# Kernel optimization log

Measured on AMD Instinct MI355X. Metric: run time of the kernel, lower is better.

Reference implementation:

```python
"""One inference step of a hybrid diffusion / flow-matching backbone (4 interleaved layers).

Layer i uses token mixer (i mod 2): 0 = differential attention, 1 = multi-head latent attention.
Each layer is one gated mixer sub-layer with sandwich RMSNorm and adaLN modulation.

Inputs:
  x_prompt      (BATCH, SEQ, D_MODEL)            context tokens of new requests (group i)
  x_sample      (DEC_BATCH, DEC_SEQ, D_MODEL)    noisy latent grid tokens (group ii)
  cache_diff_k  (DEC_BATCH, N_DIFF, PAST_LEN, DA_HEADS, 2, DA_DH)  context keys, diff-attn layers
  cache_diff_v  (DEC_BATCH, N_DIFF, PAST_LEN, DA_HEADS, DA_DV)     context values, diff-attn layers
  cache_mla_ckv (DEC_BATCH, N_MLA, PAST_LEN, MLA_KV_LORA)          compressed context KV latents
  cache_mla_kpe (DEC_BATCH, N_MLA, PAST_LEN, MLA_ROPE)             decoupled context keys (no position)
  c             (DEC_BATCH, D_MODEL)  conditioning of latent requests
  c_ctx         (D_MODEL,)            learned constant conditioning of context tokens
  then weights (layer-stacked).
Output tuple:
  (y_prompt (BATCH, SEQ, D_MODEL), y_sample (DEC_BATCH, DEC_SEQ, D_MODEL),
   state_diff_k (BATCH, N_DIFF, SEQ, DA_HEADS, 2, DA_DH), state_diff_v (BATCH, N_DIFF, SEQ, DA_HEADS, DA_DV),
   state_mla_ckv (BATCH, N_MLA, SEQ, MLA_KV_LORA), state_mla_kpe (BATCH, N_MLA, SEQ, MLA_ROPE))
with N_DIFF = ceil(DEPTH/2), N_MLA = floor(DEPTH/2).
"""
import math
import jax, jax.numpy as jnp
from jax import lax

D_MODEL = 1024
BATCH = 16
SEQ = 256
DEPTH = 4
DEC_BATCH = 4
DEC_SEQ = 1024
PAST_LEN = 256

GRID_W = 64
N_MIXERS = 2
MIX_WIDTH = D_MODEL
DA_HEADS = 8
DA_DH = 64
DA_DV = 2 * DA_DH
DA_IN = 2 * DA_HEADS * 2 * DA_DH + DA_HEADS * DA_DV + MIX_WIDTH
MLA_HEADS = 8
MLA_Q_LORA = 384
MLA_KV_LORA = 256
MLA_NOPE = 128
MLA_ROPE = 64
MLA_DV = 128
MLA_IN = MLA_Q_LORA + MLA_KV_LORA + MLA_ROPE + MIX_WIDTH
ROPE_THETA = 10000.0
NORM_EPS = 1e-6
Q_BLOCK = 128


F32 = jnp.float32


def rmsnorm(x, g):
    xf = x.astype(F32)
    y = xf * lax.rsqrt(jnp.mean(xf * xf, axis=-1, keepdims=True) + NORM_EPS)
    return (y * g.astype(F32)).astype(x.dtype)


def axial_rope(n_tokens, dim):
    rows = n_tokens // GRID_W
    row = jnp.repeat(jnp.arange(rows), GRID_W).astype(F32)
    col = jnp.tile(jnp.arange(GRID_W), rows).astype(F32)
    n_freq = dim // 4
    inv = ROPE_THETA ** (-jnp.arange(n_freq, dtype=F32) / n_freq)
    ang = jnp.concatenate([row[:, None] * inv, col[:, None] * inv], axis=-1)
    return jnp.cos(ang), jnp.sin(ang)


def apply_rope(x, cos, sin):
    shape = (cos.shape[0],) + (1,) * (x.ndim - 3) + (cos.shape[-1],)
    cos = cos.reshape(shape)
    sin = sin.reshape(shape)
    xf = x.astype(F32)
    half = x.shape[-1] // 2
    x1, x2 = xf[..., :half], xf[..., half:]
    out = jnp.concatenate([x1 * cos - x2 * sin, x1 * sin + x2 * cos], axis=-1)
    return out.astype(x.dtype)


def ada_mod(cond, w, b):
    m = jax.nn.silu(cond) @ w + b
    if m.ndim == 2:
        m = m[:, None, :]
    shift, scale, gate = jnp.split(m, 3, axis=-1)
    return shift, scale, gate


def map_query_blocks(fn, q):
    b, s = q.shape[0], q.shape[1]
    if s % Q_BLOCK != 0 or s <= Q_BLOCK:
        return fn(q)
    nb = s // Q_BLOCK
    qb = jnp.swapaxes(q.reshape((b, nb, Q_BLOCK) + q.shape[2:]), 0, 1)
    out = jnp.swapaxes(lax.map(fn, qb), 0, 1)
    return out.reshape((b, s) + out.shape[3:])


def diff_project(h, w_in):
    b, s = h.shape[:2]
    proj = h @ w_in
    nq = DA_HEADS * 2 * DA_DH
    q, k, v, gate = jnp.split(proj, [nq, 2 * nq, 2 * nq + DA_HEADS * DA_DV], axis=-1)
    q = q.reshape(b, s, DA_HEADS, 2, DA_DH)
    k = k.reshape(b, s, DA_HEADS, 2, DA_DH)
    v = v.reshape(b, s, DA_HEADS, DA_DV)
    return q, k, v, gate


def diff_attend(q, k, v, gate, lam, lam_init, g_sub):
    scale = DA_DH ** -0.5

    def block(qb):
        s = jnp.einsum('bqhcd,bkhcd->bhcqk', qb, k, preferred_element_type=F32) * scale
        p = jax.nn.softmax(s, axis=-1)
        w = p[:, :, 0] - lam * p[:, :, 1]
        return jnp.einsum('bhqk,bkhe->bqhe', w.astype(v.dtype), v)

    o = map_query_blocks(block, q)
    o = rmsnorm(o, g_sub) * (1.0 - lam_init)
    b, sq = o.shape[:2]
    return o.reshape(b, sq, MIX_WIDTH) * jax.nn.silu(gate)


def mla_project(h, w_in, g_qa, w_qb, g_kva):
    b, s = h.shape[:2]
    proj = h @ w_in
    q_a, kv_a, k_pe, gate = jnp.split(
        proj, [MLA_Q_LORA, MLA_Q_LORA + MLA_KV_LORA, MLA_Q_LORA + MLA_KV_LORA + MLA_ROPE], axis=-1)
    q = (rmsnorm(q_a, g_qa) @ w_qb).reshape(b, s, MLA_HEADS, MLA_NOPE + MLA_ROPE)
    c_kv = rmsnorm(kv_a, g_kva)
    return q, c_kv, k_pe, gate


def mla_rope(q, k_pe, cos, sin):
    q_pe = apply_rope(q[..., MLA_NOPE:], cos, sin)
    q = jnp.concatenate([q[..., :MLA_NOPE], q_pe], axis=-1)
    return q, apply_rope(k_pe, cos, sin)


def mla_attend(q, c_kv, k_pe, gate, w_kvb):
    b, sk = c_kv.shape[:2]
    kv = (c_kv @ w_kvb).reshape(b, sk, MLA_HEADS, MLA_NOPE + MLA_DV)
    k_nope, v = kv[..., :MLA_NOPE], kv[..., MLA_NOPE:]
    k = jnp.concatenate(
        [k_nope, jnp.broadcast_to(k_pe[:, :, None, :], (b, sk, MLA_HEADS, MLA_ROPE))], axis=-1)
    scale = (MLA_NOPE + MLA_ROPE) ** -0.5

    def block(qb):
        s = jnp.einsum('bqhd,bkhd->bhqk', qb, k, preferred_element_type=F32) * scale
        p = jax.nn.softmax(s, axis=-1)
        return jnp.einsum('bhqk,bkhe->bqhe', p.astype(v.dtype), v)

    o = map_query_blocks(block, q)
    sq = o.shape[1]
    return o.reshape(b, sq, MIX_WIDTH) * jax.nn.silu(gate)


def setup_inputs(seed: int = 0) -> dict:
    key = jax.random.key(seed)
    ks = iter(jax.random.split(key, 32))
    n_diff = (DEPTH + 1) // 2
    n_mla = DEPTH // 2

    def nrm(shape, scale=1.0):
        return jax.random.normal(next(ks), shape, F32) * scale

    def gain(shape):
        return 1.0 + nrm(shape, 0.05)

    return {
        'x_prompt': nrm((BATCH, SEQ, D_MODEL)),
        'x_sample': nrm((DEC_BATCH, DEC_SEQ, D_MODEL)),
        'cache_diff_k': nrm((DEC_BATCH, n_diff, PAST_LEN, DA_HEADS, 2, DA_DH)),
        'cache_diff_v': nrm((DEC_BATCH, n_diff, PAST_LEN, DA_HEADS, DA_DV)),
        'cache_mla_ckv': nrm((DEC_BATCH, n_mla, PAST_LEN, MLA_KV_LORA)),
        'cache_mla_kpe': nrm((DEC_BATCH, n_mla, PAST_LEN, MLA_ROPE)),
        'c': nrm((DEC_BATCH, D_MODEL)),
        'c_ctx': nrm((D_MODEL,)),
        'w_ada': nrm((DEPTH, D_MODEL, 3 * D_MODEL), 0.5 * D_MODEL ** -0.5),
        'b_ada': nrm((DEPTH, 3 * D_MODEL), 0.01),
        'g_pre': gain((DEPTH, D_MODEL)),
        'g_post': gain((DEPTH, D_MODEL)),
        'w_out': nrm((DEPTH, MIX_WIDTH, D_MODEL), MIX_WIDTH ** -0.5),
        'da_w_in': nrm((n_diff, D_MODEL, DA_IN), D_MODEL ** -0.5),
        'da_lam_q1': nrm((n_diff, DA_DH), 0.1),
        'da_lam_k1': nrm((n_diff, DA_DH), 0.1),
        'da_lam_q2': nrm((n_diff, DA_DH), 0.1),
        'da_lam_k2': nrm((n_diff, DA_DH), 0.1),
        'da_g_sub': gain((n_diff, DA_DV)),
        'mla_w_in': nrm((n_mla, D_MODEL, MLA_IN), D_MODEL ** -0.5),
        'mla_g_qa': gain((n_mla, MLA_Q_LORA)),
        'mla_w_qb': nrm((n_mla, MLA_Q_LORA, MLA_HEADS * (MLA_NOPE + MLA_ROPE)), MLA_Q_LORA ** -0.5),
        'mla_g_kva': gain((n_mla, MLA_KV_LORA)),
        'mla_w_kvb': nrm((n_mla, MLA_KV_LORA, MLA_HEADS * (MLA_NOPE + MLA_DV)), MLA_KV_LORA ** -0.5),
    }


def reference(x_prompt, x_sample, cache_diff_k, cache_diff_v, cache_mla_ckv, cache_mla_kpe,
              c, c_ctx, w_ada, b_ada, g_pre, g_post, w_out,
              da_w_in, da_lam_q1, da_lam_k1, da_lam_q2, da_lam_k2, da_g_sub,
              mla_w_in, mla_g_qa, mla_w_qb, mla_g_kva, mla_w_kvb):
    x_ctx = x_prompt
    x_lat = x_sample
    s_lat = x_lat.shape[1]
    rope_da = axial_rope(s_lat, DA_DH)
    rope_mla = axial_rope(s_lat, MLA_ROPE)
    st_dk, st_dv, st_ckv, st_kpe = [], [], [], []

    for i in range(DEPTH):
        j = i // N_MIXERS
        kind = i % N_MIXERS
        sh_c, sc_c, gt_c = ada_mod(c_ctx, w_ada[i], b_ada[i])
        sh_l, sc_l, gt_l = ada_mod(c, w_ada[i], b_ada[i])
        hc = rmsnorm(x_ctx, g_pre[i]) * (1.0 + sc_c) + sh_c
        hl = rmsnorm(x_lat, g_pre[i]) * (1.0 + sc_l) + sh_l

        if kind == 0:
            lam_init = 0.8 - 0.6 * math.exp(-0.3 * i)
            lam = (jnp.exp(jnp.sum(da_lam_q1[j].astype(F32) * da_lam_k1[j].astype(F32)))
                   - jnp.exp(jnp.sum(da_lam_q2[j].astype(F32) * da_lam_k2[j].astype(F32)))
                   + lam_init)
            qc, kc, vc, gc = diff_project(hc, da_w_in[j])
            st_dk.append(kc)
            st_dv.append(vc)
            oc = diff_attend(qc, kc, vc, gc, lam, lam_init, da_g_sub[j])
            ql, kl, vl, gl = diff_project(hl, da_w_in[j])
            ql = apply_rope(ql, *rope_da)
            kl = apply_rope(kl, *rope_da)
            kl = jnp.concatenate([kl, cache_diff_k[:, j]], axis=1)
            vl = jnp.concatenate([vl, cache_diff_v[:, j]], axis=1)
            ol = diff_attend(ql, kl, vl, gl, lam, lam_init, da_g_sub[j])
        else:
            qc, ckv_c, kpe_c, gc = mla_project(hc, mla_w_in[j], mla_g_qa[j], mla_w_qb[j], mla_g_kva[j])
            st_ckv.append(ckv_c)
            st_kpe.append(kpe_c)
            oc = mla_attend(qc, ckv_c, kpe_c, gc, mla_w_kvb[j])
            ql, ckv_l, kpe_l, gl = mla_project(hl, mla_w_in[j], mla_g_qa[j], mla_w_qb[j], mla_g_kva[j])
            ql, kpe_l = mla_rope(ql, kpe_l, *rope_mla)
            ckv_all = jnp.concatenate([ckv_l, cache_mla_ckv[:, j]], axis=1)
            kpe_all = jnp.concatenate([kpe_l, cache_mla_kpe[:, j]], axis=1)
            ol = mla_attend(ql, ckv_all, kpe_all, gl, mla_w_kvb[j])

        x_ctx = x_ctx + gt_c * rmsnorm(oc @ w_out[i], g_post[i])
        x_lat = x_lat + gt_l * rmsnorm(ol @ w_out[i], g_post[i])

    state_diff_k = jnp.stack(st_dk, axis=1)
    state_diff_v = jnp.stack(st_dv, axis=1)
    state_mla_ckv = jnp.stack(st_ckv, axis=1)
    state_mla_kpe = jnp.stack(st_kpe, axis=1)
    return (x_ctx, x_lat, state_diff_k, state_diff_v, state_mla_ckv, state_mla_kpe)
```

## Files before the change

kernel.hip:

```cpp
#include <hip/hip_runtime.h>
#include <hip/hip_cooperative_groups.h>
#include <cstdio>
namespace cg = cooperative_groups;

#ifndef MULTI_LAUNCH
#define MULTI_LAUNCH 0
#endif

typedef unsigned short u16;
typedef __attribute__((ext_vector_type(8))) short bf16x8;
typedef __attribute__((ext_vector_type(4))) float f32x4;
typedef __attribute__((ext_vector_type(4))) unsigned u32x4;
typedef __attribute__((ext_vector_type(2))) unsigned u32x2;

#define DEVI __device__ __forceinline__

struct Params {
  const float* in[24];
  float* out;
  unsigned char* ws;
  int ph_lo, ph_hi;
};

constexpr size_t MBy = 1u << 20;
// ... 37 lines not shown
constexpr float LOG2E = 1.4426950408889634f;

enum { I_XP = 0, I_XS, I_CDK, I_CDV, I_CCKV, I_CKPE, I_C, I_CCTX, I_WADA, I_BADA, I_GPRE, I_GPOST, I_WOUT,
       I_DAWIN, I_LQ1, I_LK1, I_LQ2, I_LK2, I_GSUB, I_MWIN, I_GQA, I_WQB, I_GKVA, I_WKVB };

DEVI int tidx() { int t = threadIdx.x; asm volatile("" : "+v"(t)); return t; }
DEVI u16 f2bf(float f) {
  unsigned u = __float_as_uint(f);
  u += 0x7fffu + ((u >> 16) & 1u);
  return (u16)(u >> 16);
}
typedef __attribute__((ext_vector_type(2))) float f32x2_t;
typedef __attribute__((ext_vector_type(2))) __bf16 bf16x2_t;
DEVI unsigned pk2(float a, float b) {
  f32x2_t v = {a, b};
  bf16x2_t r = __builtin_convertvector(v, bf16x2_t);
  return __builtin_bit_cast(unsigned, r);
}
DEVI float bf2f(unsigned v) { return __uint_as_float(v << 16); }
DEVI void st_bf4(u16* p, f32x4 v) {
  uint2 u; u.x = pk2(v[0], v[1]); u.y = pk2(v[2], v[3]);
  *(uint2*)p = u;
}
DEVI void st_f4(float* p, f32x4 v) { *(float4*)p = make_float4(v[0], v[1], v[2], v[3]); }
DEVI f32x4 mfma16(bf16x8 a, bf16x8 b, f32x4 c) { return __builtin_amdgcn_mfma_f32_16x16x32_bf16(a, b, c, 0, 0, 0); }
DEVI float silu(float x) { return x * __builtin_amdgcn_rcpf(1.f + __builtin_amdgcn_exp2f(-1.4426950408889634f * x)); }
DEVI float xshfl(float v, int m) { return __shfl_xor(v, m, 64); }

DEVI void rope4(f32x4& x1, f32x4& x2, const float* cs, const float* sn) {
  float4 c = *(const float4*)cs; float4 s = *(const float4*)sn;
  f32x4 a = x1, b = x2;
  x1[0] = a[0] * c.x - b[0] * s.x; x2[0] = a[0] * s.x + b[0] * c.x;
  x1[1] = a[1] * c.y - b[1] * s.y; x2[1] = a[1] * s.y + b[1] * c.y;
  x1[2] = a[2] * c.z - b[2] * s.z; x2[2] = a[2] * s.z + b[2] * c.z;
  x1[3] = a[3] * c.w - b[3] * s.w; x2[3] = a[3] * s.w + b[3] * c.w;
}

constexpr int LDT = 64;
constexpr int TILE_ELEMS = 128 * LDT;
constexpr int SMEM_BYTES = (256 + 128) * 64 * 2;

template <bool SWAP>
DEVI void gemm_core(const u16* __restrict__ A, int lda, const u16* __restrict__ B, int ldb, int K,
                    int m0, int n0, u16* smem, f32x4 (&acc)[8][4]) {
  const int tid = tidx(), lane = tid & 63, w = tid >> 6;
  const int wm = w >> 1, wn = w & 1;
  const int g = lane >> 4, li = lane & 15;
  u16* As = smem;
  u16* Bs = smem + 256 * 64;
  const int lr = tid >> 3, lc = (tid & 7) * 8;
  const u16* ap = A + (size_t)(m0 + lr) * lda + lc;
  const u16* bp = B + (size_t)(n0 + lr) * ldb + lc;
  const int wsw = (((tid & 7) ^ (lr & 7)) * 8);
  u16* sa = As + lr * 64 + wsw;
  u16* sb = Bs + lr * 64 + wsw;
  const int rs0 = ((g ^ (li & 7)) * 8), rs1 = (((4 + g) ^ (li & 7)) * 8);
  const u16* Ard = As + (wm * 128 + li) * 64;
  const u16* Brd = Bs + (wn * 64 + li) * 64;
  u32x4 ra[8], rb[4];
#define GLOAD(KT_) { const int k0_ = (KT_) << 6; \
    _Pragma("unroll") for (int i = 0; i < 8; ++i) ra[i] = *(const u32x4*)(ap + (size_t)i * 32 * lda + k0_); \
    _Pragma("unroll") for (int i = 0; i < 4; ++i) rb[i] = *(const u32x4*)(bp + (size_t)i * 32 * ldb + k0_); }
#define SSTORE() { _Pragma("unroll") for (int i = 0; i < 8; ++i) *(u32x4*)(sa + 32 * i * 64) = ra[i]; \
// ... 76 lines not shown
        if (!isLat) {
          const int s = sb + r0;
          float* sv = P.out + OUT_SV + ((size_t)((b * 2 + j) * 256 + s)) * 1024 + col;
#pragma unroll
          for (int jj = 0; jj < 4; ++jj) sv[(size_t)jj * 1024] = acc[mt][nt][jj];
          st_bf4(vtc + ((size_t)((b * 8 + h) * 128 + e)) * 256 + s, acc[mt][nt]);
        } else {
          const int t = tb + r0;
          st_bf4(vtl + ((size_t)((bl * 8 + h) * 128 + e)) * 1280 + t, acc[mt][nt]);
        }
      }
    }
  } else {
    const float qs = 0.125f * LOG2E;
#pragma unroll
    for (int mt = 0; mt < 8; ++mt) {
      const int rl = mt * 16 + li, row = mb + rl;
      if (region <= 1 && isLat) {
        const int t = tb + rl;
#pragma unroll
        for (int nt = 0; nt < 2; ++nt)
          rope4(acc[mt][nt], acc[mt][nt + 2], ropeC + t * 32 + nt * 16 + g * 4, ropeS + t * 32 + nt * 16 + g * 4);
      }
#pragma unroll
      for (int nt = 0; nt < 4; ++nt) {
        const int col = nb + nt * 16 + g * 4;
        f32x4 v = acc[mt][nt];
        if (region == 0) {
          v *= qs;
          st_bf4((u16*)(P.ws + WS_Q) + (size_t)row * 1024 + col, v);
        } else if (region == 1) {
          const int c2 = col - 1024;
          if (!isLat) {
            st_f4(P.out + OUT_SK + ((size_t)((b * 2 + j) * 256 + sb + rl)) * 1024 + c2, v);
            st_bf4((u16*)(P.ws + WS_CTXK) + (size_t)row * 1024 + c2, v);
          } else {
            st_bf4((u16*)(P.ws + WS_KDLAT) + (size_t)j * KDLAT_J + ((size_t)(bl * 1280 + tb + rl)) * 1024 + c2, v);
          }
        } else {
#pragma unroll
          for (int jj = 0; jj < 4; ++jj) v[jj] = silu(v[jj]);
          st_bf4((u16*)(P.ws + WS_G) + (size_t)row * 1024 + (col - 3072), v);
        }
      }
    }
  }
}

DEVI void tile_mla_in(const Params& P, int j, int tile, u16* smem) {
  int tm_, tn_; patch_tile(xcd_remap(tile, 448), 14, 7, tm_, tn_);
  const int m0 = tm_ * 256, n0 = tn_ * 128;
  const u16* A = (const u16*)(P.ws + WS_H);
  const u16* B = (const u16*)(P.ws + WS_WMLAIN) + (size_t)j * 1792 * 1024;
  f32x4 acc[8][4];
  zero_acc(acc);
  gemm_core<true>(A, 1024, B, 1024, 1024, m0, n0, smem, acc);

  const int lane = tidx() & 63, w = tidx() >> 6, wm = w >> 1, wn = w & 1, g = lane >> 4, li = lane & 15;
  const int mb = m0 + wm * 128, nb = n0 + wn * 64;
  const bool isLat = mb >= 4096;
  const int b = mb >> 8, sb = mb & 255, bl = (mb - 4096) >> 10, tb = (mb - 4096) & 1023;
  const float* ropeC = (const float*)(P.ws + WS_ROPE);
  const float* ropeS = ropeC + 1024 * 32;
  if (nb >= 1728) return;
#pragma unroll
  for (int mt = 0; mt < 8; ++mt) {
    const int rl = mt * 16 + li, row = mb + rl;
    if (nb < 640) {
      float ss = 0.f;
#pragma unroll
      for (int nt = 0; nt < 4; ++nt)
#pragma unroll
        for (int jj = 0; jj < 4; ++jj) ss += acc[mt][nt][jj] * acc[mt][nt][jj];
      ss += xshfl(ss, 16);
      ss += xshfl(ss, 32);
      if (nb < 384) {
        if (g == 0) ((float*)(P.ws + WS_SSQQ))[row * 8 + (nb >> 6)] = ss;
#pragma unroll
        for (int nt = 0; nt < 4; ++nt)
          st_bf4((u16*)(P.ws + WS_QA) + (size_t)row * 384 + nb + nt * 16 + g * 4, acc[mt][nt]);
      } else {
        if (g == 0) ((float*)(P.ws + WS_SSQKV))[row * 4 + ((nb - 384) >> 6)] = ss;
        const int arow = isLat ? (4096 + bl * 1280 + tb + rl) : row;
#pragma unroll
        for (int nt = 0; nt < 4; ++nt) {
          const int c2 = nb - 384 + nt * 16 + g * 4;
          st_bf4((u16*)(P.ws + WS_CKVA) + (size_t)j * CKVA_J + (size_t)arow * 256 + c2, acc[mt][nt]);
          if (!isLat) st_f4((float*)(P.ws + WS_KVRAW) + (size_t)row * 256 + c2, acc[mt][nt]);
        }
      }
    } else if (nb == 640) {
      if (isLat) {
        const int t = tb + rl;
#pragma unroll
        for (int nt = 0; nt < 2; ++nt)
          rope4(acc[mt][nt], acc[mt][nt + 2], ropeC + t * 32 + nt * 16 + g * 4, ropeS + t * 32 + nt * 16 + g * 4);
      }
#pragma unroll
      for (int nt = 0; nt < 4; ++nt) {
        const int d = nt * 16 + g * 4;
        if (!isLat) {
          st_f4(P.out + OUT_KPE + ((size_t)((b * 2 + j) * 256 + sb + rl)) * 64 + d, acc[mt][nt]);
          u16* kd = (u16*)(P.ws + WS_CTXK) + ((size_t)(b * 8) * 256 + sb + rl) * 192 + 128 + d;
#pragma unroll
          for (int h = 0; h < 8; ++h) st_bf4(kd + (size_t)h * 256 * 192, acc[mt][nt]);
        } else {
          u16* kd = (u16*)(P.ws + WS_KMLAT) + (size_t)j * KMLAT_J + ((size_t)(bl * 8) * 1280 + tb + rl) * 192 + 128 + d;
#pragma unroll
          for (int h = 0; h < 8; ++h) st_bf4(kd + (size_t)h * 1280 * 192, acc[mt][nt]);
        }
      }
    } else {
#pragma unroll
      for (int nt = 0; nt < 4; ++nt) {
        f32x4 v = acc[mt][nt];
#pragma unroll
        for (int jj = 0; jj < 4; ++jj) v[jj] = silu(v[jj]);
        st_bf4((u16*)(P.ws + WS_G) + (size_t)row * 1024 + (nb - 704 + nt * 16 + g * 4), v);
      }
    }
  }
}

DEVI void tile_qb(const Params& P, int j, int tile, u16* smem) {
  int tm_, tn_; patch_tile(xcd_remap(tile, 384), 12, 6, tm_, tn_);
  const int m0 = tm_ * 256, n0 = tn_ * 128;
  const u16* A = (const u16*)(P.ws + WS_QA);
  const u16* B = (const u16*)(P.ws + WS_WQB) + (size_t)j * 1536 * 384;
  f32x4 acc[8][4];
  zero_acc(acc);
  gemm_core<true>(A, 384, B, 384, 384, m0, n0, smem, acc);
  const int lane = tidx() & 63, w = tidx() >> 6, wm = w >> 1, wn = w & 1, g = lane >> 4, li = lane & 15;
  const int mb = m0 + wm * 128, nb = n0 + wn * 64;
  const bool isLat = mb >= 4096;
  const int tb = (mb - 4096) & 1023;
  const float* ropeC = (const float*)(P.ws + WS_ROPE);
  const float* ropeS = ropeC + 1024 * 32;
  const float* ssq = (const float*)(P.ws + WS_SSQQ);
  const bool isRope = (nb % 192) == 128;
  const float qs = 0.07216878364870322f * LOG2E;
#pragma unroll
  for (int mt = 0; mt < 8; ++mt) {
    const int rl = mt * 16 + li, row = mb + rl;
    float ss = 0.f;
#pragma unroll
    for (int i = 0; i < 6; ++i) ss += ssq[row * 8 + i];
    const float r = rsqrtf(ss * (1.f / 384.f) + EPS) * qs;
    if (isRope && isLat) {
      const int t = tb + rl;
#pragma unroll
      for (int nt = 0; nt < 2; ++nt)
        rope4(acc[mt][nt], acc[mt][nt + 2], ropeC + t * 32 + nt * 16 + g * 4, ropeS + t * 32 + nt * 16 + g * 4);
    }
#pragma unroll
    for (int nt = 0; nt < 4; ++nt) {
      f32x4 v = acc[mt][nt] * r;
      st_bf4((u16*)(P.ws + WS_Q) + (size_t)row * 1536 + nb + nt * 16 + g * 4, v);
    }
  }
}

DEVI void tile_kvb(const Params& P, int j, int tile, u16* smem) {
  int tm_, tn_; patch_tile(xcd_remap(tile, 576), 16, 8, tm_, tn_);
  const int m0 = tm_ * 256, n0 = tn_ * 128;
  const bool tileLat = m0 >= 4096;
  const bool fresh = !tileLat || ((m0 - 4096) % 1280) < 1024;
  const u16* A = (const u16*)(P.ws + WS_CKVA) + (size_t)j * CKVA_J;
  const u16* B = (const u16*)(P.ws + (fresh ? WS_WKVBG : WS_WKVB)) + (size_t)j * 2048 * 256;
  const bool isV = (n0 >> 7) & 1;
  const int h = n0 >> 8;
  f32x4 acc[8][4];
  zero_acc(acc);
  if (isV) gemm_core<false>(A, 256, B, 256, 256, m0, n0, smem, acc);
  else gemm_core<true>(A, 256, B, 256, 256, m0, n0, smem, acc);
  const int lane = tidx() & 63, w = tidx() >> 6, wm = w >> 1, wn = w & 1, g = lane >> 4, li = lane & 15;
  const int mb = m0 + wm * 128;
  int b, keyb, Sk, tokb;
  u16 *Kd, *Vd;
  if (!tileLat) {
    b = mb >> 8; keyb = mb & 255; Sk = 256; tokb = mb;
    Kd = (u16*)(P.ws + WS_CTXK); Vd = (u16*)(P.ws + WS_VTCTX);
  } else {
    const int r2 = mb - 4096;
    b = r2 / 1280; keyb = r2 % 1280; Sk = 1280; tokb = 4096 + b * 1024 + keyb;
    Kd = (u16*)(P.ws + WS_KMLAT) + (size_t)j * KMLAT_J; Vd = (u16*)(P.ws + WS_VTLATM);
  }
  const float* ssq = (const float*)(P.ws + WS_SSQKV);
  if (!isV) {
#pragma unroll
    for (int mt = 0; mt < 8; ++mt) {
      const int rl = mt * 16 + li;
      float r = 1.f;
      if (fresh) {
        const float4 s4 = *(const float4*)(ssq + (size_t)(tokb + rl) * 4);
        r = rsqrtf((s4.x + s4.y + s4.z + s4.w) * (1.f / 256.f) + EPS);
      }
#pragma unroll
      for (int nt = 0; nt < 4; ++nt) {
        const int dd = wn * 64 + nt * 16 + g * 4;
        st_bf4(Kd + ((size_t)((b * 8 + h) * Sk + keyb + rl)) * 192 + dd, acc[mt][nt] * r);
      }
    }
  } else {
#pragma unroll
    for (int mt = 0; mt < 8; ++mt) {
      const int r0 = mt * 16 + g * 4;
      f32x4 rr = {1.f, 1.f, 1.f, 1.f};
      if (fresh) {
#pragma unroll
        for (int jj = 0; jj < 4; ++jj) {
          const float4 s4 = *(const float4*)(ssq + (size_t)(tokb + r0 + jj) * 4);
          rr[jj] = rsqrtf((s4.x + s4.y + s4.z + s4.w) * (1.f / 256.f) + EPS);
        }
      }
#pragma unroll
      for (int nt = 0; nt < 4; ++nt) {
        const int e = wn * 64 + nt * 16 + li;
        st_bf4(Vd + ((size_t)((b * 8 + h) * 128 + e)) * Sk + keyb + r0, acc[mt][nt] * rr);
      }
    }
  }
}

DEVI void tile_out(const Params& P, int layer, int tile, u16* smem) {
  int tm_, tn_; patch_tile(xcd_remap(tile, 256), 8, 8, tm_, tn_);
  const int m0 = tm_ * 256, n0 = tn_ * 128;
  const u16* A = (const u16*)(P.ws + WS_O);
  const u16* B = (const u16*)(P.ws + WS_WOUT) + (size_t)layer * 1024 * 1024;
  f32x4 acc[8][4];
  zero_acc(acc);
  gemm_core<true>(A, 1024, B, 1024, 1024, m0, n0, smem, acc);
  const int lane = tidx() & 63, w = tidx() >> 6, wm = w >> 1, wn = w & 1, g = lane >> 4, li = lane & 15;
  const int mb = m0 + wm * 128, nb = n0 + wn * 64;
  float* T = (float*)(P.ws + WS_T);
#pragma unroll
  for (int mt = 0; mt < 8; ++mt)
#pragma unroll
    for (int nt = 0; nt < 4; ++nt)
      st_f4(T + (size_t)(mb + mt * 16 + li) * 1024 + nb + nt * 16 + g * 4, acc[mt][nt]);
}

template <bool DIFF>
DEVI void attn_item(const Params& P, const u16* __restrict__ Qb, int ldq, int qrow0,
                    const u16* __restrict__ Kb, int ldk, const u16* __restrict__ Vt, int Sk,
                    int h, float lam, float lam_init, const float* gsub, u16* smem) {
  constexpr int KW = DIFF ? 128 : 192;
  constexpr int KLD = KW + 16;
  constexpr int NKK = DIFF ? 2 : 6;
  constexpr int KT = DIFF ? 64 : 32;
  constexpr int NS = KT / 16;
  constexpr int NU = KT / 32;
  constexpr int KCH = KW / 8;
  constexpr int NKL = (KT * KCH) / 256;
  constexpr int VCH = KT / 8;
  constexpr int NVL = (128 * VCH) / 256;
  constexpr int VLD = KT + 8;
  u16* Ks = smem;
  u16* Vs = smem + KT * KLD;
  const int tid = tidx(), lane = tid & 63, w = tid >> 6, g = lane >> 4, li = lane & 15;

  bf16x8 qf[2][NKK];
#pragma unroll
  for (int s = 0; s < 2; ++s) {
    const int qrow = DIFF ? (qrow0 + w * 16 + li) : (qrow0 + w * 32 + s * 16 + li);
    const int qcol = DIFF ? (h * 128 + s * 64) : (h * 192);
#pragma unroll
    for (int kk = 0; kk < NKK; ++kk)
      qf[s][kk] = *(const bf16x8*)(Qb + (size_t)qrow * ldq + qcol + kk * 32 + g * 8);
  }
  f32x4 oacc[2][8];
#pragma unroll
  for (int s = 0; s < 2; ++s)
#pragma unroll
    for (int et = 0; et < 8; ++et) oacc[s][et] = (f32x4){0.f, 0.f, 0.f, 0.f};
  float mrow[2] = {-1e30f, -1e30f}, lrow[2] = {0.f, 0.f};

  u32x4 rk[NKL], rv[NVL];
  auto gload = [&](int key0) {
#pragma unroll
    for (int i = 0; i < NKL; ++i) {
      const int c = tid + 256 * i, r = c / KCH, cc = c % KCH;
      rk[i] = *(const u32x4*)(Kb + (size_t)(key0 + r) * ldk + cc * 8);
    }
#pragma unroll
    for (int i = 0; i < NVL; ++i) {
      const int c = tid + 256 * i, r = c / VCH, cc = c % VCH;
      rv[i] = *(const u32x4*)(Vt + (size_t)r * Sk + key0 + cc * 8);
    }
  };
  gload(0);
  const int NT = Sk / KT;
  for (int kt0 = 0; kt0 < NT; ++kt0) {
    __syncthreads();
#pragma unroll
    for (int i = 0; i < NKL; ++i) {
      const int c = tid + 256 * i, r = c / KCH, cc = c % KCH;
      *(u32x4*)(Ks + r * KLD + cc * 8) = rk[i];
    }
#pragma unroll
    for (int i = 0; i < NVL; ++i) {
      const int c = tid + 256 * i, r = c / VCH, cc = c % VCH;
      *(u32x4*)(Vs + r * VLD + cc * 8) = rv[i];
    }
    __syncthreads();
    if (kt0 + 1 < NT) gload((kt0 + 1) * KT);

    f32x4 st[2][NS];
#pragma unroll
    for (int s = 0; s < 2; ++s)
#pragma unroll
      for (int kt = 0; kt < NS; ++kt) st[s][kt] = (f32x4){0.f, 0.f, 0.f, 0.f};
    {
      constexpr int NF = DIFF ? NKK * NS * 2 : NKK * NS;
      auto kaddr = [&](int f) -> const u16* {
        if (DIFF) { const int s2 = f & 1, kt = (f >> 1) % NS, kk = (f >> 1) / NS; return Ks + (kt * 16 + li) * KLD + s2 * 64 + kk * 32 + g * 8; }
        else { const int kt = f % NS, kk = f / NS; return Ks + (kt * 16 + li) * KLD + kk * 32 + g * 8; }
      };
      bf16x8 kf[3];
      kf[0] = *(const bf16x8*)kaddr(0);
      kf[1] = *(const bf16x8*)kaddr(1);
#pragma unroll
      for (int f = 0; f < NF; ++f) {
        if (f + 2 < NF) kf[(f + 2) % 3] = *(const bf16x8*)kaddr(f + 2);
        __builtin_amdgcn_sched_barrier(0);
        if (DIFF) {
          const int s2 = f & 1, kt = (f >> 1) % NS, kk = (f >> 1) / NS;
          st[s2][kt] = mfma16(kf[f % 3], qf[s2][kk], st[s2][kt]);
        } else {
// ... 45 lines not shown
      }
    }
    {
      constexpr int NF = NU * 8;
      union VU { bf16x8 v; u32x2 d[2]; };
      VU vf[3];
      auto vload = [&](VU& o, int f) {
        const int u = f >> 3, et = f & 7;
        o.d[0] = *(const u32x2*)(Vs + (et * 16 + li) * VLD + (2 * u) * 16 + g * 4);
        o.d[1] = *(const u32x2*)(Vs + (et * 16 + li) * VLD + (2 * u + 1) * 16 + g * 4);
      };
      vload(vf[0], 0);
      vload(vf[1], 1);
#pragma unroll
      for (int f = 0; f < NF; ++f) {
        if (f + 2 < NF) vload(vf[(f + 2) % 3], f + 2);
        __builtin_amdgcn_sched_barrier(0);
        const int u = f >> 3, et = f & 7;
        oacc[0][et] = mfma16(vf[f % 3].v, pf[0][u], oacc[0][et]);
        oacc[1][et] = mfma16(vf[f % 3].v, pf[1][u], oacc[1][et]);
        __builtin_amdgcn_sched_barrier(0);
      }
    }
  }
#pragma unroll
  for (int s = 0; s < 2; ++s) {
    lrow[s] += xshfl(lrow[s], 16);
    lrow[s] += xshfl(lrow[s], 32);
  }
  const u16* G = (const u16*)(P.ws + WS_G);
  u16* O = (u16*)(P.ws + WS_O);
  if (DIFF) {
    const float i0 = 1.f / lrow[0], i1 = lam / lrow[1];
    float ss = 0.f;
#pragma unroll
    for (int et = 0; et < 8; ++et) {
      oacc[0][et] = oacc[0][et] * i0 - oacc[1][et] * i1;
#pragma unroll
      for (int jj = 0; jj < 4; ++jj) ss += oacc[0][et][jj] * oacc[0][et][jj];
    }
    ss += xshfl(ss, 16);
    ss += xshfl(ss, 32);
    const float rr = rsqrtf(ss * (1.f / 128.f) + EPS) * (1.f - lam_init);
    const size_t tok = (size_t)(qrow0 + w * 16 + li);
#pragma unroll
    for (int et = 0; et < 8; ++et) {
// ... 54 lines not shown
    if (it < 256) {
      const int iv = xcd_remap(it, 256);
      const int bl = iv >> 6, h = (iv >> 3) & 7, qt = iv & 7;
      const u16* Kb = (const u16*)(P.ws + WS_KMLAT) + (size_t)j * KMLAT_J + (size_t)(bl * 8 + h) * 1280 * 192;
      const u16* Vt = (const u16*)(P.ws + WS_VTLATM) + (size_t)(bl * 8 + h) * 128 * 1280;
      attn_item<false>(P, Q, 1536, 4096 + bl * 1024 + qt * 128, Kb, 192, Vt, 1280, h, 0.f, 0.f, nullptr, smem);
    } else {
      const int i2 = xcd_remap(it - 256, 256), b = i2 >> 4, h = (i2 >> 1) & 7, qt = i2 & 1;
      const u16* Kb = (const u16*)(P.ws + WS_CTXK) + (size_t)(b * 8 + h) * 256 * 192;
      const u16* Vt = (const u16*)(P.ws + WS_VTCTX) + (size_t)(b * 8 + h) * 128 * 256;
      attn_item<false>(P, Q, 1536, b * 256 + qt * 128, Kb, 192, Vt, 256, h, 0.f, 0.f, nullptr, smem);
    }
  }
}

DEVI float wave_sum(float v) {
  v += xshfl(v, 1); v += xshfl(v, 2); v += xshfl(v, 4); v += xshfl(v, 8); v += xshfl(v, 16); v += xshfl(v, 32);
  return v;
}

DEVI void ew_phase(const Params& P, int layer) {
  const int lane = tidx() & 63, w = tidx() >> 6;
  const float* ada = (const float*)(P.ws + WS_ADA);
  const float* T = (const float*)(P.ws + WS_T);
  u16* H = (u16*)(P.ws + WS_H);
  const int nl = layer + 1;
  for (int r0 = blockIdx.x * 4 + w; r0 < 4096; r0 += gridDim.x * 4) {
    float4 x[2][4], t[2][4];
#pragma unroll
    for (int q = 0; q < 2; ++q) {
      const int row = r0 + q * 4096;
      const float* xsrc = (layer <= 0) ? (q == 0 ? P.in[I_XP] + (size_t)row * 1024 : P.in[I_XS] + (size_t)(row - 4096) * 1024)
                                       : P.out + OUT_Y + (size_t)row * 1024;
#pragma unroll
      for (int i = 0; i < 4; ++i) x[q][i] = *(const float4*)(xsrc + lane * 4 + i * 256);
      if (layer >= 0) {
#pragma unroll
        for (int i = 0; i < 4; ++i) t[q][i] = *(const float4*)(T + (size_t)row * 1024 + lane * 4 + i * 256);
      }
    }
#pragma unroll
    for (int q = 0; q < 2; ++q) {
      const int row = r0 + q * 4096;
      const int cond = q == 0 ? 0 : 1 + (r0 >> 10);
      if (layer >= 0) {
        float ss = 0.f;
#pragma unroll
        for (int i = 0; i < 4; ++i)
          ss += t[q][i].x * t[q][i].x + t[q][i].y * t[q][i].y + t[q][i].z * t[q][i].z + t[q][i].w * t[q][i].w;
        ss = wave_sum(ss);
        const float rt = rsqrtf(ss * (1.f / 1024.f) + EPS);
        const float* gate = ada + (size_t)(layer * 5 + cond) * 3072 + 2048;
        const float* gp = P.in[I_GPOST] + layer * 1024;
#pragma unroll
        for (int i = 0; i < 4; ++i) {
          const int c = lane * 4 + i * 256;
          const float4 ga = *(const float4*)(gate + c);
          const float4 gq = *(const float4*)(gp + c);
          x[q][i].x += ga.x * (t[q][i].x * rt * gq.x);
          x[q][i].y += ga.y * (t[q][i].y * rt * gq.y);
          x[q][i].z += ga.z * (t[q][i].z * rt * gq.z);
// ... 42 lines not shown
  __syncthreads();
#pragma unroll
  for (int i = 0; i < 4; ++i) {
    const int idx = tid + 256 * i, kk = idx >> 4, c4 = (idx & 15) * 4;
    float* tp = tile + kk * 65 + c4;
    tp[0] = v[i].x; tp[1] = v[i].y; tp[2] = v[i].z; tp[3] = v[i].w;
  }
  __syncthreads();
#pragma unroll
  for (int i = 0; i < 2; ++i) {
    const int c = tid + 256 * i, nn = c >> 3, kc = (c & 7) * 8;
    const float* tp = tile + kc * 65 + nn;
    u32x4 u;
    u[0] = pk2(tp[0], tp[65]); u[1] = pk2(tp[2 * 65], tp[3 * 65]); u[2] = pk2(tp[4 * 65], tp[5 * 65]); u[3] = pk2(tp[6 * 65], tp[7 * 65]);
    *(u32x4*)(dst + (size_t)(n0 + nn) * ldd + k0 + kc) = u;
  }
}

constexpr int N_ADA = 384;
constexpr int N_TWOUT = 1024, N_TDAIN = 2048, N_TMLAIN = 896, N_TQB = 288, N_TKVB = 256, N_TCV = 512;
constexpr int N_ROPE = 128, N_LAM = 1, N_CDK = 1024, N_CCKV = 256, N_CKPE = 64;
constexpr int P0_ITEMS = N_ADA + N_TWOUT + N_TDAIN + N_TMLAIN + N_TQB + N_TKVB + N_TCV + N_ROPE + N_LAM + N_CDK + N_CCKV + N_CKPE;

DEVI void prep_phase(const Params& P, u16* smem) {
  float* fs = (float*)smem;
  const int tid = tidx();
  for (int item = blockIdx.x; item < P0_ITEMS; item += gridDim.x) {
    int it = item;
    if (it < N_ADA) {
      const int layer = it / 96, cgp = it % 96;
      float* sc = fs;
      float* red = fs + 5120;
      __syncthreads();
      for (int idx = tid; idx < 5120; idx += 256) {
        const int cnd = idx >> 10, k = idx & 1023;
        const float v = cnd == 0 ? P.in[I_CCTX][k] : P.in[I_C][(cnd - 1) * 1024 + k];
        sc[idx] = silu(v);
      }
      __syncthreads();
      const int col = tid & 31, kg = tid >> 5;
      const float* wp = P.in[I_WADA] + (size_t)layer * 1024 * 3072 + cgp * 32 + col;
      float a0 = 0.f, a1 = 0.f, a2 = 0.f, a3 = 0.f, a4 = 0.f;
#pragma unroll 16
      for (int k = kg * 128; k < kg * 128 + 128; ++k) {
        const float wv = wp[(size_t)k * 3072];
        a0 += sc[k] * wv; a1 += sc[1024 + k] * wv; a2 += sc[2048 + k] * wv; a3 += sc[3072 + k] * wv; a4 += sc[4096 + k] * wv;
      }
      red[(kg * 5 + 0) * 32 + col] = a0; red[(kg * 5 + 1) * 32 + col] = a1; red[(kg * 5 + 2) * 32 + col] = a2;
      red[(kg * 5 + 3) * 32 + col] = a3; red[(kg * 5 + 4) * 32 + col] = a4;
      __syncthreads();
// ... 183 lines not shown
      __builtin_amdgcn_fence(__ATOMIC_RELEASE, "agent");
      asm volatile("s_waitcnt vmcnt(0)" ::: "memory");
      const unsigned og = xb_add(&bar[XB_TOP], 1u);
      const unsigned tg = og / nx;
      if (og + 1u == (tg + 1u) * nx) xb_add(&bar[XB_TOPGEN], 1u);
      else XB_SPIN(xb_ld(&bar[XB_TOPGEN]) == tg, bar);
      __builtin_amdgcn_fence(__ATOMIC_ACQUIRE, "agent");
      xb_add(&bar[XB_XGEN(b.x)], 1u);
      asm volatile("s_waitcnt vmcnt(0)" ::: "memory");
    } else {
      XB_SPIN(xb_ld(&bar[XB_XGEN(b.x)]) == gen, bar);
      __builtin_amdgcn_fence(__ATOMIC_ACQUIRE, "agent");
      asm volatile("s_waitcnt vmcnt(0)" ::: "memory");
    }
  }
  __syncthreads();
}
constexpr size_t WS_BAR = WS_MISC + 65536;

#ifndef EN
#define EN 0xFF
#endif
DEVI void run_phase(const Params& P, int ph, u16* smem) {
  if (ph == 0) { if (EN & 1) prep_phase(P, smem); return; }
  if (ph == 1) { if (EN & 2) ew_phase(P, -1); return; }
  int layer, sub;
  if (ph < 6) { layer = 0; sub = ph - 2; }
  else if (ph < 11) { layer = 1; sub = ph - 6; }
  else if (ph < 15) { layer = 2; sub = ph - 11; }
  else { layer = 3; sub = ph - 15; }
  const int j = layer >> 1;
  if ((layer & 1) == 0) {
    if (sub == 0) { if (EN & 4) for (int t = blockIdx.x; t < 32 * 32; t += gridDim.x) tile_diff_in(P, j, t, smem); }
    else if (sub == 1) { if (EN & 8) attn_diff_phase(P, j, smem); }
    else if (sub == 2) { if (EN & 16) for (int t = blockIdx.x; t < 32 * 8; t += gridDim.x) tile_out(P, layer, t, smem); }
    else { if (EN & 2) ew_phase(P, layer); }
  } else {
    if (sub == 0) { if (EN & 32) for (int t = blockIdx.x; t < 32 * 14; t += gridDim.x) tile_mla_in(P, j, t, smem); }
    else if (sub == 1) { if (EN & 64) mla_b_phase(P, j, smem); }
    else if (sub == 2) { if (EN & 128) attn_mla_phase(P, j, smem); }
    else if (sub == 3) { if (EN & 16) for (int t = blockIdx.x; t < 32 * 8; t += gridDim.x) tile_out(P, layer, t, smem); }
    else { if (EN & 2) ew_phase(P, layer); }
  }
}

constexpr int N_PHASES = 20;

__global__ void __launch_bounds__(256, 2) fwd_megakernel(Params P) {
  __shared__ __attribute__((aligned(16))) u16 smem[SMEM_BYTES / 2];
  __shared__ uint4 xb_words;
  if (threadIdx.x == 0) xb_words = make_uint4(0u, 0u, 0u, 0u);
  __syncthreads();
  XcdBarrier xb = xcd_barrier_post((unsigned*)(P.ws + WS_BAR), (volatile LAS unsigned*)&xb_words);
  for (int ph = P.ph_lo; ph < P.ph_hi; ++ph) {
    Params Pl = P;
    {
      size_t zoff = 0;
      asm volatile("" : "+s"(zoff));
      Pl.ws = P.ws + zoff;
      Pl.out = P.out + zoff;
    }
    run_phase(Pl, ph, smem);
#ifdef REP_MASK
    {
// ... 48 lines not shown
```

Before: 1.152 ms.

## Split prep work across later phases, double-buffer attention K/V, pack stores, bf16 out buffer

The monolithic prep phase is split into four item sets. Later sets run on idle blocks during the output-projection phases, so weight transposes overlap with compute instead of front-loading them. The attention loop gains a double-buffered shared-memory stage, with shared memory enlarged to match, so global loads and shared stores overlap with MFMA work and one barrier per iteration is dropped. GEMM epilogues use a lane-shuffle pair store to write 16-byte bf16 chunks, and the out-projection temporary is stored in bf16 rather than fp32, which reduces memory traffic but adds rounding before the residual add.

```diff
diff --git a/kernel.hip b/kernel.hip
--- a/kernel.hip
+++ b/kernel.hip
@@ -83,6 +83,20 @@
   uint2 u; u.x = pk2(v[0], v[1]); u.y = pk2(v[2], v[3]);
   *(uint2*)p = u;
 }
+DEVI void st_pair(u16* p, int g, f32x4 a, f32x4 b) {
+  const bool odd = g & 1;
+  f32x4 send, recv;
+#pragma unroll
+  for (int i = 0; i < 4; ++i) send[i] = odd ? a[i] : b[i];
+#pragma unroll
+  for (int i = 0; i < 4; ++i) recv[i] = __shfl_xor(send[i], 16, 64);
+  f32x4 lo, hi;
+#pragma unroll
+  for (int i = 0; i < 4; ++i) { lo[i] = odd ? recv[i] : a[i]; hi[i] = odd ? b[i] : recv[i]; }
+  u32x4 u;
+  u[0] = pk2(lo[0], lo[1]); u[1] = pk2(lo[2], lo[3]); u[2] = pk2(hi[0], hi[1]); u[3] = pk2(hi[2], hi[3]);
+  *(u32x4*)(p + (odd ? 16 : 0) + (g >> 1) * 8) = u;
+}
 DEVI void st_f4(float* p, f32x4 v) { *(float4*)p = make_float4(v[0], v[1], v[2], v[3]); }
 DEVI f32x4 mfma16(bf16x8 a, bf16x8 b, f32x4 c) { return __builtin_amdgcn_mfma_f32_16x16x32_bf16(a, b, c, 0, 0, 0); }
 DEVI float silu(float x) { return x * __builtin_amdgcn_rcpf(1.f + __builtin_amdgcn_exp2f(-1.4426950408889634f * x)); }
@@ -99,7 +113,7 @@
 
 constexpr int LDT = 64;
 constexpr int TILE_ELEMS = 128 * LDT;
-constexpr int SMEM_BYTES = (256 + 128) * 64 * 2;
+constexpr int SMEM_BYTES = 2 * (64 * 144 + 128 * 72) * 2;
 
 template <bool SWAP>
 DEVI void gemm_core(const u16* __restrict__ A, int lda, const u16* __restrict__ B, int ldb, int K,
@@ -222,26 +236,25 @@
         for (int nt = 0; nt < 2; ++nt)
           rope4(acc[mt][nt], acc[mt][nt + 2], ropeC + t * 32 + nt * 16 + g * 4, ropeS + t * 32 + nt * 16 + g * 4);
       }
-#pragma unroll
-      for (int nt = 0; nt < 4; ++nt) {
-        const int col = nb + nt * 16 + g * 4;
-        f32x4 v = acc[mt][nt];
-        if (region == 0) {
-          v *= qs;
-          st_bf4((u16*)(P.ws + WS_Q) + (size_t)row * 1024 + col, v);
-        } else if (region == 1) {
-          const int c2 = col - 1024;
-          if (!isLat) {
-            st_f4(P.out + OUT_SK + ((size_t)((b * 2 + j) * 256 + sb + rl)) * 1024 + c2, v);
-            st_bf4((u16*)(P.ws + WS_CTXK) + (size_t)row * 1024 + c2, v);
-          } else {
-            st_bf4((u16*)(P.ws + WS_KDLAT) + (size_t)j * KDLAT_J + ((size_t)(bl * 1280 + tb + rl)) * 1024 + c2, v);
-          }
-        } else {
-#pragma unroll
-          for (int jj = 0; jj < 4; ++jj) v[jj] = silu(v[jj]);
-          st_bf4((u16*)(P.ws + WS_G) + (size_t)row * 1024 + (col - 3072), v);
+      if (region == 1 && !isLat) {
+#pragma unroll
+        for (int nt = 0; nt < 4; ++nt)
+          st_f4(P.out + OUT_SK + ((size_t)((b * 2 + j) * 256 + sb + rl)) * 1024 + (nb - 1024) + nt * 16 + g * 4, acc[mt][nt]);
+      }
+      u16* dst;
+      if (region == 0) dst = (u16*)(P.ws + WS_Q) + (size_t)row * 1024 + nb;
+      else if (region == 1) dst = isLat ? (u16*)(P.ws + WS_KDLAT) + (size_t)j * KDLAT_J + ((size_t)(bl * 1280 + tb + rl)) * 1024 + (nb - 1024)
+                                        : (u16*)(P.ws + WS_CTXK) + (size_t)row * 1024 + (nb - 1024);
+      else dst = (u16*)(P.ws + WS_G) + (size_t)row * 1024 + (nb - 3072);
+#pragma unroll
+      for (int np = 0; np < 2; ++np) {
+        f32x4 va = acc[mt][2 * np], vb = acc[mt][2 * np + 1];
+        if (region == 0) { va *= qs; vb *= qs; }
+        else if (region == 3) {
+#pragma unroll
+          for (int jj = 0; jj < 4; ++jj) { va[jj] = silu(va[jj]); vb[jj] = silu(vb[jj]); }
         }
+        st_pair(dst + np * 32, g, va, vb);
       }
     }
   }
@@ -277,17 +290,19 @@
       if (nb < 384) {
         if (g == 0) ((float*)(P.ws + WS_SSQQ))[row * 8 + (nb >> 6)] = ss;
 #pragma unroll
-        for (int nt = 0; nt < 4; ++nt)
-          st_bf4((u16*)(P.ws + WS_QA) + (size_t)row * 384 + nb + nt * 16 + g * 4, acc[mt][nt]);
+        for (int np = 0; np < 2; ++np)
+          st_pair((u16*)(P.ws + WS_QA) + (size_t)row * 384 + nb + np * 32, g, acc[mt][2 * np], acc[mt][2 * np + 1]);
       } else {
         if (g == 0) ((float*)(P.ws + WS_SSQKV))[row * 4 + ((nb - 384) >> 6)] = ss;
         const int arow = isLat ? (4096 + bl * 1280 + tb + rl) : row;
 #pragma unroll
         for (int nt = 0; nt < 4; ++nt) {
           const int c2 = nb - 384 + nt * 16 + g * 4;
-          st_bf4((u16*)(P.ws + WS_CKVA) + (size_t)j * CKVA_J + (size_t)arow * 256 + c2, acc[mt][nt]);
           if (!isLat) st_f4((float*)(P.ws + WS_KVRAW) + (size_t)row * 256 + c2, acc[mt][nt]);
         }
+#pragma unroll
+        for (int np = 0; np < 2; ++np)
+          st_pair((u16*)(P.ws + WS_CKVA) + (size_t)j * CKVA_J + (size_t)arow * 256 + (nb - 384) + np * 32, g, acc[mt][2 * np], acc[mt][2 * np + 1]);
       }
     } else if (nb == 640) {
       if (isLat) {
@@ -312,11 +327,11 @@
       }
     } else {
 #pragma unroll
-      for (int nt = 0; nt < 4; ++nt) {
-        f32x4 v = acc[mt][nt];
-#pragma unroll
-        for (int jj = 0; jj < 4; ++jj) v[jj] = silu(v[jj]);
-        st_bf4((u16*)(P.ws + WS_G) + (size_t)row * 1024 + (nb - 704 + nt * 16 + g * 4), v);
+      for (int np = 0; np < 2; ++np) {
+        f32x4 va = acc[mt][2 * np], vb = acc[mt][2 * np + 1];
+#pragma unroll
+        for (int jj = 0; jj < 4; ++jj) { va[jj] = silu(va[jj]); vb[jj] = silu(vb[jj]); }
+        st_pair((u16*)(P.ws + WS_G) + (size_t)row * 1024 + (nb - 704) + np * 32, g, va, vb);
       }
     }
   }
@@ -353,10 +368,8 @@
         rope4(acc[mt][nt], acc[mt][nt + 2], ropeC + t * 32 + nt * 16 + g * 4, ropeS + t * 32 + nt * 16 + g * 4);
     }
 #pragma unroll
-    for (int nt = 0; nt < 4; ++nt) {
-      f32x4 v = acc[mt][nt] * r;
-      st_bf4((u16*)(P.ws + WS_Q) + (size_t)row * 1536 + nb + nt * 16 + g * 4, v);
-    }
+    for (int np = 0; np < 2; ++np)
+      st_pair((u16*)(P.ws + WS_Q) + (size_t)row * 1536 + nb + np * 32, g, acc[mt][2 * np] * r, acc[mt][2 * np + 1] * r);
   }
 }
 
@@ -396,10 +409,8 @@
         r = rsqrtf((s4.x + s4.y + s4.z + s4.w) * (1.f / 256.f) + EPS);
       }
 #pragma unroll
-      for (int nt = 0; nt < 4; ++nt) {
-        const int dd = wn * 64 + nt * 16 + g * 4;
-        st_bf4(Kd + ((size_t)((b * 8 + h) * Sk + keyb + rl)) * 192 + dd, acc[mt][nt] * r);
-      }
+      for (int np = 0; np < 2; ++np)
+        st_pair(Kd + ((size_t)((b * 8 + h) * Sk + keyb + rl)) * 192 + wn * 64 + np * 32, g, acc[mt][2 * np] * r, acc[mt][2 * np + 1] * r);
     }
   } else {
 #pragma unroll
@@ -432,12 +443,12 @@
   gemm_core<true>(A, 1024, B, 1024, 1024, m0, n0, smem, acc);
   const int lane = tidx() & 63, w = tidx() >> 6, wm = w >> 1, wn = w & 1, g = lane >> 4, li = lane & 15;
   const int mb = m0 + wm * 128, nb = n0 + wn * 64;
-  float* T = (float*)(P.ws + WS_T);
+  u16* T = (u16*)(P.ws + WS_T);
 #pragma unroll
   for (int mt = 0; mt < 8; ++mt)
 #pragma unroll
-    for (int nt = 0; nt < 4; ++nt)
-      st_f4(T + (size_t)(mb + mt * 16 + li) * 1024 + nb + nt * 16 + g * 4, acc[mt][nt]);
+    for (int np = 0; np < 2; ++np)
+      st_pair(T + (size_t)(mb + mt * 16 + li) * 1024 + nb + np * 32, g, acc[mt][2 * np], acc[mt][2 * np + 1]);
 }
 
 template <bool DIFF>
@@ -455,8 +466,7 @@
   constexpr int VCH = KT / 8;
   constexpr int NVL = (128 * VCH) / 256;
   constexpr int VLD = KT + 8;
-  u16* Ks = smem;
-  u16* Vs = smem + KT * KLD;
+  constexpr int STAGE = KT * KLD + 128 * VLD;
   const int tid = tidx(), lane = tid & 63, w = tid >> 6, g = lane >> 4, li = lane & 15;
 
   bf16x8 qf[2][NKK];
@@ -488,22 +498,33 @@
       rv[i] = *(const u32x4*)(Vt + (size_t)r * Sk + key0 + cc * 8);
     }
   };
-  gload(0);
-  const int NT = Sk / KT;
-  for (int kt0 = 0; kt0 < NT; ++kt0) {
-    __syncthreads();
+  auto sstore = [&](int buf) {
+    u16* Kw = smem + buf * STAGE;
+    u16* Vw = Kw + KT * KLD;
 #pragma unroll
     for (int i = 0; i < NKL; ++i) {
       const int c = tid + 256 * i, r = c / KCH, cc = c % KCH;
-      *(u32x4*)(Ks + r * KLD + cc * 8) = rk[i];
+      *(u32x4*)(Kw + r * KLD + cc * 8) = rk[i];
     }
 #pragma unroll
     for (int i = 0; i < NVL; ++i) {
       const int c = tid + 256 * i, r = c / VCH, cc = c % VCH;
-      *(u32x4*)(Vs + r * VLD + cc * 8) = rv[i];
-    }
-    __syncthreads();
-    if (kt0 + 1 < NT) gload((kt0 + 1) * KT);
+      *(u32x4*)(Vw + r * VLD + cc * 8) = rv[i];
+    }
+  };
+  const int NT = Sk / KT;
+  gload(0);
+  __syncthreads();
+  sstore(0);
+  gload(NT > 1 ? KT : 0);
+  __syncthreads();
+  for (int kt0 = 0; kt0 < NT; ++kt0) {
+    const u16* Ks = smem + (kt0 & 1) * STAGE;
+    const u16* Vs = Ks + KT * KLD;
+    if (kt0 + 1 < NT) {
+      sstore((kt0 + 1) & 1);
+      gload((kt0 + 2 < NT ? kt0 + 2 : NT - 1) * KT);
+    }
 
     f32x4 st[2][NS];
 #pragma unroll
@@ -595,6 +616,7 @@
         __builtin_amdgcn_sched_barrier(0);
       }
     }
+    __syncthreads();
   }
 #pragma unroll
   for (int s = 0; s < 2; ++s) {
@@ -695,7 +717,7 @@
 DEVI void ew_phase(const Params& P, int layer) {
   const int lane = tidx() & 63, w = tidx() >> 6;
   const float* ada = (const float*)(P.ws + WS_ADA);
-  const float* T = (const float*)(P.ws + WS_T);
+  const u16* T = (const u16*)(P.ws + WS_T);
   u16* H = (u16*)(P.ws + WS_H);
   const int nl = layer + 1;
   for (int r0 = blockIdx.x * 4 + w; r0 < 4096; r0 += gridDim.x * 4) {
@@ -709,7 +731,10 @@
       for (int i = 0; i < 4; ++i) x[q][i] = *(const float4*)(xsrc + lane * 4 + i * 256);
       if (layer >= 0) {
 #pragma unroll
-        for (int i = 0; i < 4; ++i) t[q][i] = *(const float4*)(T + (size_t)row * 1024 + lane * 4 + i * 256);
+        for (int i = 0; i < 4; ++i) {
+          const u32x2 tv = *(const u32x2*)(T + (size_t)row * 1024 + lane * 4 + i * 256);
+          t[q][i] = make_float4(bf2f(tv[0] & 0xffffu), bf2f(tv[0] >> 16), bf2f(tv[1] & 0xffffu), bf2f(tv[1] >> 16));
+        }
       }
     }
 #pragma unroll
@@ -798,10 +823,28 @@
 constexpr int N_ROPE = 128, N_LAM = 1, N_CDK = 1024, N_CCKV = 256, N_CKPE = 64;
 constexpr int P0_ITEMS = N_ADA + N_TWOUT + N_TDAIN + N_TMLAIN + N_TQB + N_TKVB + N_TCV + N_ROPE + N_LAM + N_CDK + N_CCKV + N_CKPE;
 
-DEVI void prep_phase(const Params& P, u16* smem) {
+constexpr int PI_A = N_ADA, PI_D = PI_A + N_TWOUT, PI_M = PI_D + N_TDAIN, PI_Q = PI_M + N_TMLAIN, PI_K = PI_Q + N_TQB, PI_C = PI_K + N_TKVB;
+DEVI int prep_map(int set, int n) {
+  int lo[4], hi[4];
+  if (set == 0)      { lo[0] = 0;          hi[0] = PI_A;        lo[1] = PI_A;       hi[1] = PI_A + 256;  lo[2] = PI_D;        hi[2] = PI_D + 1024; lo[3] = PI_C;       hi[3] = P0_ITEMS; }
+  else if (set == 1) { lo[0] = PI_M;       hi[0] = PI_M + 448;  lo[1] = PI_Q;       hi[1] = PI_Q + 144;  lo[2] = PI_K;        hi[2] = PI_K + 128;  lo[3] = PI_A + 256; hi[3] = PI_A + 512; }
+  else if (set == 2) { lo[0] = PI_D + 1024; hi[0] = PI_D + 2048; lo[1] = PI_A + 512; hi[1] = PI_A + 768;  lo[2] = 0;           hi[2] = 0;           lo[3] = 0;          hi[3] = 0; }
+  else               { lo[0] = PI_M + 448; hi[0] = PI_M + 896;  lo[1] = PI_Q + 144; hi[1] = PI_Q + 288;  lo[2] = PI_K + 128;  hi[2] = PI_K + 256;  lo[3] = PI_A + 768; hi[3] = PI_A + 1024; }
+#pragma unroll
+  for (int r = 0; r < 4; ++r) {
+    const int c = hi[r] - lo[r];
+    if (n < c) return lo[r] + n;
+    n -= c;
+  }
+  return -1;
+}
+
+DEVI void prep_phase(const Params& P, u16* smem, int set, int bid, int nb) {
   float* fs = (float*)smem;
   const int tid = tidx();
-  for (int item = blockIdx.x; item < P0_ITEMS; item += gridDim.x) {
+  for (int n = bid; ; n += nb) {
+    const int item = prep_map(set, n);
+    if (item < 0) break;
     int it = item;
     if (it < N_ADA) {
       const int layer = it / 96, cgp = it % 96;
@@ -1031,7 +1074,7 @@
 #define EN 0xFF
 #endif
 DEVI void run_phase(const Params& P, int ph, u16* smem) {
-  if (ph == 0) { if (EN & 1) prep_phase(P, smem); return; }
+  if (ph == 0) { if (EN & 1) prep_phase(P, smem, 0, blockIdx.x, gridDim.x); return; }
   if (ph == 1) { if (EN & 2) ew_phase(P, -1); return; }
   int layer, sub;
   if (ph < 6) { layer = 0; sub = ph - 2; }
@@ -1042,13 +1085,24 @@
   if ((layer & 1) == 0) {
     if (sub == 0) { if (EN & 4) for (int t = blockIdx.x; t < 32 * 32; t += gridDim.x) tile_diff_in(P, j, t, smem); }
     else if (sub == 1) { if (EN & 8) attn_diff_phase(P, j, smem); }
-    else if (sub == 2) { if (EN & 16) for (int t = blockIdx.x; t < 32 * 8; t += gridDim.x) tile_out(P, layer, t, smem); }
+    else if (sub == 2) {
+      if (EN & 16) for (int t = blockIdx.x; t < 32 * 8; t += gridDim.x) tile_out(P, layer, t, smem);
+      const int pset = layer == 0 ? 1 : 3;
+      if (gridDim.x >= 512) { if (blockIdx.x >= 256) prep_phase(P, smem, pset, blockIdx.x - 256, gridDim.x - 256); }
+      else prep_phase(P, smem, pset, blockIdx.x, gridDim.x);
+    }
     else { if (EN & 2) ew_phase(P, layer); }
   } else {
     if (sub == 0) { if (EN & 32) for (int t = blockIdx.x; t < 32 * 14; t += gridDim.x) tile_mla_in(P, j, t, smem); }
     else if (sub == 1) { if (EN & 64) mla_b_phase(P, j, smem); }
     else if (sub == 2) { if (EN & 128) attn_mla_phase(P, j, smem); }
-    else if (sub == 3) { if (EN & 16) for (int t = blockIdx.x; t < 32 * 8; t += gridDim.x) tile_out(P, layer, t, smem); }
+    else if (sub == 3) {
+      if (EN & 16) for (int t = blockIdx.x; t < 32 * 8; t += gridDim.x) tile_out(P, layer, t, smem);
+      if (layer == 1) {
+        if (gridDim.x >= 512) { if (blockIdx.x >= 256) prep_phase(P, smem, 2, blockIdx.x - 256, gridDim.x - 256); }
+        else prep_phase(P, smem, 2, blockIdx.x, gridDim.x);
+      }
+    }
     else { if (EN & 2) ew_phase(P, layer); }
   }
 }
```

After: 1.093 ms. 5.2% less time.
